# Kernel optimization log

Measured on AMD Instinct MI355X. Metric: run time of the kernel, lower is better.

## Reference

```python
"""Hybrid decoder layer: parallel forgetting-attention (FoX) and sliding-window GQA with attention sinks + ALiBi,
merged by per-channel sigmoid gates (Griffin-style), Mamba-style SiLU gate per branch, adaLN conditioning,
DeepNorm post-normalisation.

Inputs:  x (BATCH, SEQ, D_MODEL) float32, c (BATCH, D_MODEL) float32, per-layer parameters with leading DEPTH axis.
Output:  (BATCH, SEQ, D_MODEL).
"""
import jax, jax.numpy as jnp
from jax import lax
import numpy as np

D_MODEL = 2048
BATCH = 1
SEQ = 8192
DEPTH = 1

FOX_HEADS = 8
FOX_HEAD_DIM = 128
FOX_WIDTH = FOX_HEADS * FOX_HEAD_DIM
SWA_Q_HEADS = 16
SWA_KV_HEADS = 4
SWA_HEAD_DIM = 64
SWA_GROUP = SWA_Q_HEADS // SWA_KV_HEADS
SWA_WIDTH = SWA_Q_HEADS * SWA_HEAD_DIM
SWA_KV_WIDTH = SWA_KV_HEADS * SWA_HEAD_DIM
WINDOW = 128
Q_BLOCK = 128
LN_EPS = 1e-5
NEG_INF = -1e30
DEEPNORM_ALPHA = (2.0 * DEPTH) ** 0.25
DEEPNORM_BETA = (8.0 * DEPTH) ** -0.25

_SPLIT_SIZES = (FOX_WIDTH, FOX_WIDTH, FOX_WIDTH, FOX_HEADS,
                SWA_WIDTH, SWA_KV_WIDTH, SWA_KV_WIDTH,
                FOX_WIDTH, SWA_WIDTH,
                D_MODEL, D_MODEL)
IN_WIDTH = sum(_SPLIT_SIZES)
SPLIT_IDX = tuple(int(v) for v in np.cumsum(_SPLIT_SIZES)[:-1])


def _layer_norm(x):
    xf = x.astype(jnp.float32)
    mu = jnp.mean(xf, axis=-1, keepdims=True)
    var = jnp.mean(jnp.square(xf - mu), axis=-1, keepdims=True)
    return ((xf - mu) * lax.rsqrt(var + LN_EPS)).astype(x.dtype)


def _forgetting_attention(q, k, v, fgate_logit, b_f):
    B, S, H, Dh = q.shape
    log_f = jax.nn.log_sigmoid(fgate_logit.astype(jnp.float32) + b_f.astype(jnp.float32))
    cum = jnp.cumsum(log_f, axis=1)
    cum_k = cum.transpose(0, 2, 1)[:, :, None, :]
    nb = S // Q_BLOCK
    qb = q.reshape(B, nb, Q_BLOCK, H, Dh).transpose(1, 0, 2, 3, 4)
    cqb = cum.reshape(B, nb, Q_BLOCK, H).transpose(1, 0, 2, 3)
    qpos = jnp.arange(S, dtype=jnp.int32).reshape(nb, Q_BLOCK)
    kpos = jnp.arange(S, dtype=jnp.int32)
    scale = Dh ** -0.5

    def block(args):
        qi, ci, pi = args
        s = jnp.einsum('bqhd,bkhd->bhqk', qi, k).astype(jnp.float32) * scale
        s = s + ci.transpose(0, 2, 1)[..., None] - cum_k
        mask = kpos[None, :] <= pi[:, None]
        s = jnp.where(mask[None, None], s, NEG_INF)
        p = jax.nn.softmax(s, axis=-1).astype(v.dtype)
        return jnp.einsum('bhqk,bkhd->bqhd', p, v)

    out = lax.map(block, (qb, cqb, qpos))
    return out.transpose(1, 0, 2, 3, 4).reshape(B, S, H * Dh)


def _sliding_window_attention(q, k, v, sinks):
    B, S, HQ, d = q.shape
    nb = S // WINDOW
    qb = q.reshape(B, nb, WINDOW, SWA_KV_HEADS, SWA_GROUP, d)
    kb = k.reshape(B, nb, WINDOW, SWA_KV_HEADS, d)
    vb = v.reshape(B, nb, WINDOW, SWA_KV_HEADS, d)
    pad = ((0, 0), (1, 0), (0, 0), (0, 0), (0, 0))
    kk = jnp.concatenate([jnp.pad(kb, pad)[:, :-1], kb], axis=2)
    vv = jnp.concatenate([jnp.pad(vb, pad)[:, :-1], vb], axis=2)
    s = jnp.einsum('bnqhgd,bnkhd->bnhgqk', qb, kk).astype(jnp.float32) * (d ** -0.5)
    i = jnp.arange(WINDOW, dtype=jnp.int32)[:, None]
    j = jnp.arange(2 * WINDOW, dtype=jnp.int32)[None, :]
    dist = (i - j + WINDOW)
    n = jnp.arange(nb, dtype=jnp.int32)[:, None, None]
    kpos_abs = n * WINDOW - WINDOW + j[None]
    valid = (dist[None] >= 0) & (dist[None] < WINDOW) & (kpos_abs >= 0)
    slopes = 2.0 ** (-8.0 * (jnp.arange(HQ, dtype=jnp.float32) + 1.0) / HQ)
    slopes = slopes.reshape(SWA_KV_HEADS, SWA_GROUP)
    s = s - slopes[:, :, None, None] * dist.astype(jnp.float32)
    s = jnp.where(valid[None, :, None, None], s, NEG_INF)
    sink = jnp.broadcast_to(sinks.astype(jnp.float32).reshape(SWA_KV_HEADS, SWA_GROUP)[:, :, None, None],
                            s.shape[:-1] + (1,))
    p = jax.nn.softmax(jnp.concatenate([s, sink], axis=-1), axis=-1)[..., :-1].astype(v.dtype)
    out = jnp.einsum('bnhgqk,bnkhd->bnqhgd', p, vv)
    return out.reshape(B, S, HQ * d)


def setup_inputs(seed: int = 0) -> dict:
    key = jax.random.key(seed)
    ks = jax.random.split(key, 13)
    f32 = jnp.float32
    nrm = lambda k, shape, s: jax.random.normal(k, shape, f32) * s
    x = nrm(ks[0], (BATCH, SEQ, D_MODEL), 1.0)
    c = nrm(ks[1], (BATCH, D_MODEL), 1.0)
    w_ada = nrm(ks[2], (DEPTH, D_MODEL, 3 * D_MODEL), 0.5 * D_MODEL ** -0.5)
    b_ada = nrm(ks[3], (DEPTH, 3 * D_MODEL), 0.02)
    w_in = nrm(ks[4], (DEPTH, D_MODEL, IN_WIDTH), D_MODEL ** -0.5)
    b_f = jnp.linspace(2.0, 7.0, FOX_HEADS, dtype=f32)[None, :] + nrm(ks[5], (DEPTH, FOX_HEADS), 0.1)
    attn_sinks = nrm(ks[6], (DEPTH, SWA_Q_HEADS), 1.0)
    w_br_fox = nrm(ks[7], (DEPTH, FOX_WIDTH, D_MODEL), DEEPNORM_BETA * FOX_WIDTH ** -0.5)
    w_br_swa = nrm(ks[8], (DEPTH, SWA_WIDTH, D_MODEL), DEEPNORM_BETA * SWA_WIDTH ** -0.5)
    w_out = nrm(ks[9], (DEPTH, D_MODEL, D_MODEL), DEEPNORM_BETA * D_MODEL ** -0.5)
    ln_g = 1.0 + nrm(ks[10], (DEPTH, D_MODEL), 0.02)
    ln_b = nrm(ks[11], (DEPTH, D_MODEL), 0.02)
    return {"x": x, "c": c, "w_ada": w_ada, "b_ada": b_ada, "w_in": w_in, "b_f": b_f,
            "attn_sinks": attn_sinks, "w_br_fox": w_br_fox, "w_br_swa": w_br_swa,
            "w_out": w_out, "ln_g": ln_g, "ln_b": ln_b}


def reference(x, c, w_ada, b_ada, w_in, b_f, attn_sinks, w_br_fox, w_br_swa, w_out, ln_g, ln_b):
    B, S, D = x.shape
    for l in range(DEPTH):
        ada = c @ w_ada[l] + b_ada[l]
        shift, scale, gate = jnp.split(ada, 3, axis=-1)
        h = _layer_norm(x) * (1.0 + scale[:, None, :]) + shift[:, None, :]
        proj = h @ w_in[l]
        (fq, fk, fv, flog, sq, sk, sv, g_fox, g_swa, m_fox, m_swa) = jnp.split(proj, SPLIT_IDX, axis=-1)
        o_fox = _forgetting_attention(fq.reshape(B, S, FOX_HEADS, FOX_HEAD_DIM),
                                      fk.reshape(B, S, FOX_HEADS, FOX_HEAD_DIM),
                                      fv.reshape(B, S, FOX_HEADS, FOX_HEAD_DIM),
                                      flog, b_f[l])
        o_swa = _sliding_window_attention(sq.reshape(B, S, SWA_Q_HEADS, SWA_HEAD_DIM),
                                          sk.reshape(B, S, SWA_KV_HEADS, SWA_HEAD_DIM),
                                          sv.reshape(B, S, SWA_KV_HEADS, SWA_HEAD_DIM),
                                          attn_sinks[l])
        y_fox = (o_fox * jax.nn.silu(g_fox)) @ w_br_fox[l]
        y_swa = (o_swa * jax.nn.silu(g_swa)) @ w_br_swa[l]
        merged = jax.nn.sigmoid(m_fox) * y_fox + jax.nn.sigmoid(m_swa) * y_swa
        sub = merged @ w_out[l]
        z = DEEPNORM_ALPHA * x + gate[:, None, :] * sub
        x = _layer_norm(z) * ln_g[l] + ln_b[l]
    return x
```

## Files before the change

kernel.hip:

```cpp
#include <hip/hip_runtime.h>
#include <hip/hip_cooperative_groups.h>
#include <cstdio>
#include <cstdint>
#include <cmath>
namespace cg = cooperative_groups;
namespace pg8 {
#define PG8_LAS __attribute__((address_space(3)))
typedef unsigned short bf16_t;
typedef short bf16x8 __attribute__((ext_vector_type(8)));
typedef float f32x4 __attribute__((ext_vector_type(4)));
typedef unsigned u32x4 __attribute__((ext_vector_type(4)));
constexpr int BM = 256, BK = 64, HALF = 128, HTB = HALF * BK * 2  , STAGE_BYTES = 8 * HTB, NXCD = 8, WGM = 8;

__host__ __device__ __forceinline__ int lds_byte(int r, int c) { const int st = (r >> 4) * 2 + (c >> 5), rr = r & 15, cc = c & 31, ob = rr * 64 + cc * 2; return st * 1024 + (ob ^ (((ob >> 9) & 1) << 5)); }
__host__ __device__ __forceinline__ void stage_rc(int b, int& R, int& C) { const int st = b / 1024, sb = b % 1024, swz = sb ^ (((sb >> 9) & 1) << 5); R = (st >> 1) * 16 + swz / 64; C = (st & 1) * 32 + (swz % 64) / 2; }
__host__ __device__ __forceinline__ int perm32(int rho) { const int n = rho >> 4, i = rho & 15; return 8 * (i >> 2) + 4 * n + (i & 3); }

struct Unit { int pm, pn; };
struct Gemm { const bf16_t* A; const bf16_t* Bt; int M, N, K; };

struct StaticOrder {
    int nM, nN, nwg, G, c;
    __host__ __device__ void init(int M, int N, int G_, int c_) { nM = M / BM; nN = N / BM; nwg = nM * nN; G = G_; c = c_; }
    __host__ __device__ bool next(int i, Unit& u) const {
// ... 2 lines not shown
        const int nig = WGM * nN, gid = wgid / nig, fm = gid * WGM, gsz = (nM - fm) < WGM ? (nM - fm) : WGM;
        u.pm = fm + ((wgid % nig) % gsz); u.pn = (wgid % nig) / gsz; return true;
    }
    __device__ __forceinline__ void a_ready(const Unit&) const {}
    __device__ __forceinline__ void done(const Unit&) const {}
};

__device__ __forceinline__ unsigned cvt_pk_bf16(float lo, float hi) { unsigned r; asm volatile("v_cvt_pk_bf16_f32 %0, %1, %2" : "=v"(r) : "v"(lo), "v"(hi)); return r; }
typedef float f32x2 __attribute__((ext_vector_type(2)));

typedef unsigned u32x4e __attribute__((ext_vector_type(4)));
__device__ __forceinline__ float bf_lo(unsigned w) { return __builtin_bit_cast(float, w << 16); }
__device__ __forceinline__ float bf_hi(unsigned w) { return __builtin_bit_cast(float, w & 0xffff0000u); }
__device__ __forceinline__ float sigmoidf_fast(float x) { return __builtin_amdgcn_rcpf(1.0f + __builtin_amdgcn_exp2f(-1.4426950408889634f * x)); }
constexpr int LDP = 10752;
constexpr int SEQ_ = 8192;
constexpr size_t R_FQ = 0, R_FK = (size_t)SEQ_ * 1024, R_FV = (size_t)2 * SEQ_ * 1024, R_SQ = (size_t)3 * SEQ_ * 1024, R_SK = (size_t)4 * SEQ_ * 1024, R_SV = R_SK + (size_t)SEQ_ * 256,
                 R_GF = R_SV + (size_t)SEQ_ * 256, R_GS = R_GF + (size_t)SEQ_ * 1024, R_MF = R_GS + (size_t)SEQ_ * 1024, R_MS = R_MF + (size_t)SEQ_ * 2048;
constexpr int C_FQ = 0, C_FK = 1024, C_FV = 2048, C_SQ = 3072, C_SK = 4096, C_SV = 4352, C_GF = 4608, C_GS = 5632, C_MF = 6656, C_MS = 8704;
constexpr float QS_FOX = 0.08838834764831845f * 1.4426950408889634f;
constexpr float QS_SWA = 0.125f * 1.4426950408889634f;

struct EpiProj {
    static constexpr bool PERM = true, AFTER_DRAIN = false;
    bf16_t* O;
    __device__ __forceinline__ void operator()(const f32x4 (&acc)[2][2][4][2], const Unit& u, int wr, int wc, int fr, int fq) const {
        const int pn = u.pn;
        int mode = 0; float sc = 1.f;
        size_t boff; int c0, rs, hsh;
        if (pn < 12) { const int t = pn >> 2; boff = (size_t)t * SEQ_ * 1024; c0 = t * 1024; rs = 128; hsh = 7; if (t == 0) sc = QS_FOX; }
        else if (pn < 16) { boff = (size_t)3 * SEQ_ * 1024; c0 = 3072; rs = 64; hsh = 6; sc = QS_SWA; }
        else if (pn < 18) { boff = (size_t)4 * SEQ_ * 1024 + (size_t)(pn - 16) * SEQ_ * 256; c0 = 4096 + (pn - 16) * 256; rs = 64; hsh = 6; }
        else if (pn < 26) { const int t = (pn - 18) >> 2; boff = (size_t)4 * SEQ_ * 1024 + (size_t)SEQ_ * 512 + (size_t)t * SEQ_ * 1024; c0 = 4608 + t * 1024; rs = 1024; hsh = 31; mode = 1; }
        else { const int t = (pn - 26) >> 3; boff = (size_t)6 * SEQ_ * 1024 + (size_t)SEQ_ * 512 + (size_t)t * SEQ_ * 2048; c0 = 6656 + t * 2048; rs = 2048; hsh = 31; mode = 2; }
        const int row0 = u.pm * BM + wr * 64 + fr; const int crel0 = pn * BM + wc * 32 + 8 * fq - c0;
#pragma unroll
        for (int bj = 0; bj < 2; ++bj) { const int crel = crel0 + bj * HALF;
            const int head = (hsh == 31) ? 0 : (crel >> hsh), d = (hsh == 31) ? crel : (crel & ((1 << hsh) - 1));
            bf16_t* colp = O + boff + (size_t)head * SEQ_ * rs + d;
#pragma unroll
            for (int ai = 0; ai < 2; ++ai)
#pragma unroll
                for (int m = 0; m < 4; ++m) { f32x4 v0 = acc[ai][bj][m][0], v1 = acc[ai][bj][m][1];
                    if (mode == 0) { v0 = v0 * sc; v1 = v1 * sc; }
                    else {
#pragma unroll
                        for (int e = 0; e < 4; ++e) { const float s0 = sigmoidf_fast(v0[e]), s1 = sigmoidf_fast(v1[e]); v0[e] = (mode == 1) ? v0[e] * s0 : s0; v1[e] = (mode == 1) ? v1[e] * s1 : s1; }
                    }
                    u32x4e w; w.x = cvt_pk_bf16(v0[0], v0[1]); w.y = cvt_pk_bf16(v0[2], v0[3]); w.z = cvt_pk_bf16(v1[0], v1[1]); w.w = cvt_pk_bf16(v1[2], v1[3]);
                    *(u32x4e*)(colp + (size_t)(row0 + ai * HALF + m * 16) * rs) = w; } }
    }
};
struct EpiPartial {
    static constexpr bool PERM = true, AFTER_DRAIN = false;
    float* part; const bf16_t* sig;
    __device__ __forceinline__ void operator()(const f32x4 (&acc)[2][2][4][2], const Unit& u, int wr, int wc, int fr, int fq) const {
        const int row0 = u.pm * BM + wr * 64 + fr; const int col0 = u.pn * BM + wc * 32 + 8 * fq;
#pragma unroll
        for (int ai = 0; ai < 2; ++ai)
#pragma unroll
            for (int m = 0; m < 4; ++m) { const size_t r = (size_t)(row0 + ai * HALF + m * 16);
#pragma unroll
                for (int bj = 0; bj < 2; ++bj) { const int c = col0 + bj * HALF;
                    const u32x4e s = *(const u32x4e*)(sig + r * 2048 + c);
                    f32x4 v0 = acc[ai][bj][m][0], v1 = acc[ai][bj][m][1];
                    v0[0] *= bf_lo(s.x); v0[1] *= bf_hi(s.x); v0[2] *= bf_lo(s.y); v0[3] *= bf_hi(s.y);
                    v1[0] *= bf_lo(s.z); v1[1] *= bf_hi(s.z); v1[2] *= bf_lo(s.w); v1[3] *= bf_hi(s.w);
                    float* p = part + r * 2048 + c; *(f32x4*)p = v0; *(f32x4*)(p + 4) = v1; }
                asm volatile("" ::: "memory"); }
    }
};
struct EpiMerge {
    static constexpr bool PERM = true, AFTER_DRAIN = false;
    const float* part; const bf16_t* sig; bf16_t* O;
    __device__ __forceinline__ void operator()(const f32x4 (&acc)[2][2][4][2], const Unit& u, int wr, int wc, int fr, int fq) const {
        const int row0 = u.pm * BM + wr * 64 + fr; const int col0 = u.pn * BM + wc * 32 + 8 * fq;
#pragma unroll
        for (int ai = 0; ai < 2; ++ai)
#pragma unroll
            for (int m = 0; m < 4; ++m) { const size_t r = (size_t)(row0 + ai * HALF + m * 16);
#pragma unroll
                for (int bj = 0; bj < 2; ++bj) { const int c = col0 + bj * HALF;
                    const u32x4e s = *(const u32x4e*)(sig + r * 2048 + c);
                    const float* p = part + r * 2048 + c; const f32x4 p0 = *(const f32x4*)p, p1 = *(const f32x4*)(p + 4);
                    f32x4 v0 = acc[ai][bj][m][0], v1 = acc[ai][bj][m][1];
                    v0[0] = p0[0] + v0[0] * bf_lo(s.x); v0[1] = p0[1] + v0[1] * bf_hi(s.x); v0[2] = p0[2] + v0[2] * bf_lo(s.y); v0[3] = p0[3] + v0[3] * bf_hi(s.y);
                    v1[0] = p1[0] + v1[0] * bf_lo(s.z); v1[1] = p1[1] + v1[1] * bf_hi(s.z); v1[2] = p1[2] + v1[2] * bf_lo(s.w); v1[3] = p1[3] + v1[3] * bf_hi(s.w);
                    u32x4e w; w.x = cvt_pk_bf16(v0[0], v0[1]); w.y = cvt_pk_bf16(v0[2], v0[3]); w.z = cvt_pk_bf16(v1[0], v1[1]); w.w = cvt_pk_bf16(v1[2], v1[3]);
                    *(u32x4e*)(O + r * 2048 + c) = w; }
                asm volatile("" ::: "memory"); }
    }
};
struct EpiZ {
    static constexpr bool PERM = true, AFTER_DRAIN = false;
    const float* x; const float* gate; float* z; float alpha;
    __device__ __forceinline__ void operator()(const f32x4 (&acc)[2][2][4][2], const Unit& u, int wr, int wc, int fr, int fq) const {
        const int row0 = u.pm * BM + wr * 64 + fr; const int col0 = u.pn * BM + wc * 32 + 8 * fq;
#pragma unroll
        for (int bj = 0; bj < 2; ++bj) { const int c = col0 + bj * HALF;
            const f32x4 g0 = *(const f32x4*)(gate + c), g1 = *(const f32x4*)(gate + c + 4);
#pragma unroll
            for (int ai = 0; ai < 2; ++ai)
#pragma unroll
                for (int m = 0; m < 4; ++m) { const size_t r = (size_t)(row0 + ai * HALF + m * 16);
                    const float* xp = x + r * 2048 + c; const f32x4 x0 = *(const f32x4*)xp, x1 = *(const f32x4*)(xp + 4);
                    const f32x4 v0 = x0 * alpha + g0 * acc[ai][bj][m][0], v1 = x1 * alpha + g1 * acc[ai][bj][m][1];
                    float* zp = z + r * 2048 + c; *(f32x4*)zp = v0; *(f32x4*)(zp + 4) = v1;
                    asm volatile("" ::: "memory"); } }
    }
};

template <class Epi, class Sched, bool ALIGN_EPI = false, bool SP2 = false>
__device__ __forceinline__ void gemm_phase(PG8_LAS unsigned char* lds, const Gemm g, const Sched& S, const Epi& E) {
    const int tid = threadIdx.x, wid = __builtin_amdgcn_readfirstlane(tid >> 6), lane = tid & 63, wr = wid >> 2, wc = wid & 3, fr = lane & 15, fq = lane >> 4;
    const int K = g.K, nt = K / BK;
    unsigned voffA[2], voffB[2];
#pragma unroll
// ... 27 lines not shown
            for (int m = 0; m < 4; ++m)
#pragma unroll
                for (int n = 0; n < 2; ++n) acc[a][b][m][n] = (f32x4){0.f, 0.f, 0.f, 0.f};
    bf16x8 At[4][2], B0[2][2], B1[2][2];
    const char* cA = (const char*)g.A + (size_t)cur.pm * tstep; const char* cB = (const char*)g.Bt + (size_t)cur.pn * tstep;
    S.a_ready(cur);
    if constexpr (SP2) {
        PG8_STAGE(PG8_SB(0, 0), cB, voffB); PG8_STAGE(PG8_SB(0, 1), cB + hstep, voffB); PG8_STAGE(PG8_SA(0, 0), cA, voffA); PG8_STAGE(PG8_SA(0, 1), cA + hstep, voffA);
        if (wr == 1) PG8_BAR;
        PG8_WAIT_V(2); PG8_BAR;
        PG8_STAGE(PG8_SB(1, 0), cB + kstep, voffB); PG8_STAGE(PG8_SA(1, 0), cA + kstep, voffA); PG8_STAGE(PG8_SB(1, 1), cB + hstep + kstep, voffB);
        PG8_WAIT_V(6); PG8_BAR;
    } else {
        PG8_STAGE(PG8_SB(0, 0), cB, voffB); PG8_STAGE(PG8_SA(0, 0), cA, voffA); PG8_STAGE(PG8_SB(0, 1), cB + hstep, voffB); PG8_STAGE(PG8_SA(0, 1), cA + hstep, voffA);
        if (wr == 1) PG8_BAR;
        PG8_WAIT_V(4); PG8_BAR;
        PG8_STAGE(PG8_SB(1, 0), cB + kstep, voffB); PG8_STAGE(PG8_SA(1, 0), cA + kstep, voffA); PG8_STAGE(PG8_SB(1, 1), cB + hstep + kstep, voffB);
        PG8_WAIT_V(6); PG8_BAR;
    }
    for (;;) {
        const bool has_next = S.next(ui + 1, nxt);
        const char* nA = has_next ? (const char*)g.A + (size_t)nxt.pm * tstep : cA; const char* nB = has_next ? (const char*)g.Bt + (size_t)nxt.pn * tstep : cB;
        for (int t = 0; t < nt; t += 2) {
            const bool last = (t == nt - 2);
            const char* a1 = cA + (size_t)(t + 1) * kstep;
            const char* a2 = last ? nA : cA + (size_t)(t + 2) * kstep; const char* b2 = last ? nB : cB + (size_t)(t + 2) * kstep;
            const char* a3 = a2 + kstep; const char* b3 = b2 + kstep;
            if (last && has_next) S.a_ready(nxt);
            if constexpr (SP2) {
            PG8_LDB(B0, 0, 0); PG8_LDB(B1, 0, 1); PG8_SCHED; PG8_LDA(At, 0, 0); PG8_STAGE(PG8_SA(1, 1), a1 + hstep, voffA);
            PG8_WAIT_V(8); PG8_WAIT_L(0); PG8_BAR; PG8_MMA(0, 0, At, B0); PG8_MMA(0, 1, At, B1); PG8_BAR; PG8_SCHED;
            PG8_LDA(At, 0, 1); PG8_STAGE(PG8_SB(0, 0), b2, voffB); PG8_STAGE(PG8_SB(0, 1), b2 + hstep, voffB); PG8_STAGE(PG8_SA(0, 0), a2, voffA);
            PG8_WAIT_V(8); PG8_WAIT_L(0); PG8_BAR; PG8_MMA(1, 0, At, B0); PG8_MMA(1, 1, At, B1); PG8_BAR; PG8_SCHED;
            PG8_LDB(B0, 1, 0); PG8_LDB(B1, 1, 1); PG8_SCHED; PG8_LDA(At, 1, 0); PG8_STAGE(PG8_SA(0, 1), a2 + hstep, voffA);
            PG8_WAIT_V(8); PG8_WAIT_L(0); PG8_BAR; PG8_MMA(0, 0, At, B0); PG8_MMA(0, 1, At, B1); PG8_BAR; PG8_SCHED;
            PG8_LDA(At, 1, 1); PG8_STAGE(PG8_SB(1, 0), b3, voffB); PG8_STAGE(PG8_SB(1, 1), b3 + hstep, voffB); PG8_STAGE(PG8_SA(1, 0), a3, voffA);
            PG8_WAIT_V(8); PG8_WAIT_L(0); PG8_BAR; PG8_MMA(1, 0, At, B0); PG8_MMA(1, 1, At, B1); PG8_BAR; PG8_SCHED;
            } else {
            PG8_LDB(B0, 0, 0); PG8_SCHED; PG8_LDA(At, 0, 0); PG8_STAGE(PG8_SA(1, 1), a1 + hstep, voffA);
            PG8_WAIT_L(8); PG8_BAR; PG8_WAIT_L(0); PG8_MMA(0, 0, At, B0); PG8_BAR; PG8_SCHED;
            PG8_LDB(B1, 0, 1); PG8_STAGE(PG8_SB(0, 0), b2, voffB);
            PG8_BAR; PG8_WAIT_L(0); PG8_MMA(0, 1, At, B1); PG8_BAR;
            PG8_LDA(At, 0, 1); PG8_STAGE(PG8_SA(0, 0), a2, voffA);
            PG8_BAR; PG8_WAIT_L(0); PG8_MMA(1, 0, At, B0); PG8_BAR; PG8_SCHED;
            PG8_STAGE(PG8_SB(0, 1), b2 + hstep, voffB);
            PG8_WAIT_V(6); PG8_BAR; PG8_MMA(1, 1, At, B1); PG8_BAR;
// ... 69 lines not shown
constexpr size_t WS_AF = 264 * MiB;
constexpr size_t WS_AS = 280 * MiB;
constexpr size_t WS_END = 296 * MiB;
constexpr size_t WS_SCR = 296 * MiB;

constexpr int LDS_BYTES = 147456, LDS_MISC_OFF = LDS_BYTES - 64;

__device__ __forceinline__ unsigned f2bf(float f) { unsigned u = __builtin_bit_cast(unsigned, f); return (u + 0x7fffu + ((u >> 16) & 1u)) >> 16; }
__device__ __forceinline__ unsigned pk2(float lo, float hi) { return f2bf(lo) | (f2bf(hi) << 16); }
__device__ __forceinline__ float bf2f(bf16 v) { return __builtin_bit_cast(float, (unsigned)v << 16); }
__device__ __forceinline__ float wave_sum(float v) {
#pragma unroll
    for (int o = 1; o < 64; o <<= 1) v += __shfl_xor(v, o);
    return v;
}
__device__ __forceinline__ float wave_max(float v) {
#pragma unroll
    for (int o = 1; o < 64; o <<= 1) v = fmaxf(v, __shfl_xor(v, o));
    return v;
}

struct Args { const float* in[12]; float* out; unsigned char* ws; int ph_lo, ph_hi, var, pad; };

__device__ __forceinline__ void p0_transpose_item(const float* W, int K, int ldw, int N, bf16* WT, LAS float* scr, int item, int lane) {
    const int nblk = N / 32, kb = item / nblk, nb = item % nblk, k0 = 64 * kb, n0 = 32 * nb;
#pragma unroll 8
    for (int i = 0; i < 32; ++i) { const int kk = 2 * i + (lane >> 5); scr[kk * 33 + (lane & 31)] = W[(size_t)(k0 + kk) * ldw + n0 + (lane & 31)]; }
    LDS_WAIT(); asm volatile("" ::: "memory");
    const int c = lane & 7;
#pragma unroll
    for (int j = 0; j < 4; ++j) { const int n = (lane >> 3) + 8 * j; const LAS float* s = scr + (8 * c) * 33 + n;
        v4u o; o.x = pk2(s[0 * 33], s[1 * 33]); o.y = pk2(s[2 * 33], s[3 * 33]); o.z = pk2(s[4 * 33], s[5 * 33]); o.w = pk2(s[6 * 33], s[7 * 33]);
        *(v4u*)(WT + (size_t)(n0 + n) * K + k0 + 8 * c) = o; }
    LDS_WAIT(); asm volatile("" ::: "memory");
}

__device__ __forceinline__ void phase0(const Args& a, LAS unsigned char* lds) {
    const int tid = threadIdx.x, lane = tid & 63, wave = tid >> 6, G = gridDim.x;
    const float* c = a.in[1]; const float* w_ada = a.in[2]; const float* b_ada = a.in[3];
    float* ada = (float*)(a.ws + WS_ADA);
    LAS float* red = (LAS float*)lds;
    for (int cb = blockIdx.x; cb < 256; cb += G) {
        const int c4 = tid % 6, ks = tid / 6;
        f32x4 acc = {0.f, 0.f, 0.f, 0.f};
        if (ks < 85) {
            for (int k = ks; k < DM; k += 85) { const f32x4 w = *(const f32x4*)(w_ada + (size_t)k * 6144 + 24 * cb + 4 * c4); acc += w * c[k]; }
            *(LAS f32x4*)(red + ks * 24 + 4 * c4) = acc;
        }
        __syncthreads();
        if (tid < 24) { float s = 0.f; for (int i = 0; i < 85; ++i) s += red[i * 24 + tid]; ada[24 * cb + tid] = s + b_ada[24 * cb + tid]; }
        __syncthreads();
    }
    LAS float* scr = (LAS float*)(lds + wave * 16384);
    const int gw = blockIdx.x * NWAVES + wave, NGW = G * NWAVES;
    const float* w_in = a.in[4];
    constexpr int I_A = (DM / 64) * (3072 / 32), I_B = (DM / 64) * (7680 / 32), I_F = (1024 / 64) * (DM / 32), I_O = (DM / 64) * (DM / 32);
    constexpr int NITEMS = I_A + I_B + 2 * I_F + I_O;
    bf16* win_t = (bf16*)(a.ws + WS_WIN_T);
    for (int it = gw; it < NITEMS; it += NGW) {
        int r = it;
        if (r < I_A) { p0_transpose_item(w_in, DM, NIN, 3072, win_t, scr, r, lane); continue; } r -= I_A;
        if (r < I_B) { p0_transpose_item(w_in + 3080, DM, NIN, 7680, win_t + (size_t)3072 * DM, scr, r, lane); continue; } r -= I_B;
        if (r < I_F) { p0_transpose_item(a.in[7], 1024, DM, DM, (bf16*)(a.ws + WS_WBF_T), scr, r, lane); continue; } r -= I_F;
        if (r < I_F) { p0_transpose_item(a.in[8], 1024, DM, DM, (bf16*)(a.ws + WS_WBS_T), scr, r, lane); continue; } r -= I_F;
        p0_transpose_item(a.in[9], DM, DM, DM, (bf16*)(a.ws + WS_WOUT_T), scr, r, lane);
    }
}

__device__ __forceinline__ void phase1(const Args& a, LAS unsigned char* lds) {
    const int tid = threadIdx.x, lane = tid & 63, wave = tid >> 6, G = gridDim.x;
    const float* x = a.in[0]; const float* w_in = a.in[4]; const float* b_f = a.in[5];
    const float* ada = (const float*)(a.ws + WS_ADA);
    bf16* H = (bf16*)(a.ws + WS_H);
    float* logf_ = (float*)(a.ws + WS_LOGF);
    LAS f32x4* w8 = (LAS f32x4*)lds;
    for (int i = tid; i < 4096; i += NTHREADS) { const int k = i >> 1, half = i & 1; const int l = (k >> 2) & 63, e = k & 3, j = k >> 8;
        w8[((half * 4 + e) * 8 + j) * 64 + l] = *(const f32x4*)(w_in + (size_t)k * NIN + 3072 + 4 * half); }
    __syncthreads();
    const int gw = blockIdx.x * NWAVES + wave, NGW = G * NWAVES;
    for (int m = gw; m < SEQ; m += NGW) {
        const f32x4* xr = (const f32x4*)(x + (size_t)m * DM) + lane;
        f32x4 v[8]; float s = 0.f;
#pragma unroll
        for (int j = 0; j < 8; ++j) { v[j] = xr[64 * j]; s += (v[j].x + v[j].y) + (v[j].z + v[j].w); }
        const float mean = wave_sum(s) * (1.f / DM); float s2 = 0.f;
#pragma unroll
        for (int j = 0; j < 8; ++j) { v[j] = v[j] - mean; s2 += (v[j].x * v[j].x + v[j].y * v[j].y) + (v[j].z * v[j].z + v[j].w * v[j].w); }
        const float rstd = 1.f / sqrtf(wave_sum(s2) * (1.f / DM) + LN_EPS);
// ... 25 lines not shown
    float* dst = (float*)(a.ws + WS_CUM) + (size_t)h * SEQ + 16 * tid;
    LAS float* tot = (LAS float*)lds;
    float v[16];
#pragma unroll
    for (int i = 0; i < 4; ++i) { const f32x4 t = *((const f32x4*)src + i); v[4 * i] = t.x; v[4 * i + 1] = t.y; v[4 * i + 2] = t.z; v[4 * i + 3] = t.w; }
#pragma unroll
    for (int i = 1; i < 16; ++i) v[i] += v[i - 1];
    tot[tid] = v[15];
    __syncthreads();
    float base = 0.f;
    for (int i = 0; i < tid; ++i) base += tot[i];
#pragma unroll
    for (int i = 0; i < 4; ++i) { f32x4 t = {v[4 * i] + base, v[4 * i + 1] + base, v[4 * i + 2] + base, v[4 * i + 3] + base}; *((f32x4*)dst + i) = t; }
    __syncthreads();
}

template <bool FOX>
__device__ __forceinline__ void naive_attn(const Args& a, LAS unsigned char* lds) {
    constexpr int D = FOX ? 128 : 64, NH = FOX ? 8 : 16;
    const int tid = threadIdx.x, lane = tid & 63, wave = tid >> 6, G = gridDim.x;
    const bf16* P = (const bf16*)(a.ws + WS_PROJ);
    const float* cum = (const float*)(a.ws + WS_CUM);
    const float* sinks = a.in[6];
    bf16* O = (bf16*)(a.ws + (FOX ? WS_AF : WS_AS));
    LAS float* qs = (LAS float*)(lds + wave * 1024);
    LAS float* ps = qs + 128;
    const int gw = blockIdx.x * NWAVES + wave, NGW = G * NWAVES;
    for (int row = gw; row < SEQ * NH; row += NGW) {
        const int t = row / NH, h = row % NH;
        const bf16* Qr = P + (FOX ? pg8::R_FQ : pg8::R_SQ) + ((size_t)h * SEQ + t) * D;
        const bf16* Kb = P + (FOX ? pg8::R_FK + (size_t)h * SEQ * D : pg8::R_SK + (size_t)(h >> 2) * SEQ * D);
        const bf16* Vb = P + (FOX ? pg8::R_FV + (size_t)h * SEQ * D : pg8::R_SV + (size_t)(h >> 2) * SEQ * D);
        const bf16* Gr = P + (FOX ? pg8::R_GF : pg8::R_GS) + (size_t)t * 1024 + h * D;
        if (FOX) { qs[2 * lane] = bf2f(Qr[2 * lane]); qs[2 * lane + 1] = bf2f(Qr[2 * lane + 1]); }
        else qs[lane] = bf2f(Qr[lane]);
        LDS_WAIT();
        const float Ft = FOX ? cum[h * SEQ + t] : 0.f;
        const float slope2 = FOX ? 0.f : exp2f(-8.0f * (float)(h + 1) / 16.0f) * LOG2E;
        const int lo = FOX ? 0 : (t - 127 > 0 ? t - 127 : 0);
        float mrun = NEG_BIG, l = 0.f, o0 = 0.f, o1 = 0.f;
        for (int s0 = lo; s0 <= t; s0 += 64) {
            const int s = s0 + lane; const bool valid = s <= t;
            float xv = NEG_BIG;
            if (valid) { const bf16* kr = Kb + (size_t)s * D; float dot = 0.f;
                for (int d = 0; d < D; d += 8) { const v4u kk = *(const v4u*)(kr + d);
                    dot += qs[d] * pg8::bf_lo(kk.x) + qs[d + 1] * pg8::bf_hi(kk.x) + qs[d + 2] * pg8::bf_lo(kk.y) + qs[d + 3] * pg8::bf_hi(kk.y)
                         + qs[d + 4] * pg8::bf_lo(kk.z) + qs[d + 5] * pg8::bf_hi(kk.z) + qs[d + 6] * pg8::bf_lo(kk.w) + qs[d + 7] * pg8::bf_hi(kk.w); }
                xv = FOX ? dot + (Ft - cum[h * SEQ + s]) * LOG2E : dot - slope2 * (float)(t - s); }
            const float mx = wave_max(xv), mnew = fmaxf(mrun, mx), alpha = exp2f(mrun - mnew);
            const float p = valid ? exp2f(xv - mnew) : 0.f;
            l = l * alpha + wave_sum(p); o0 *= alpha; o1 *= alpha; mrun = mnew;
            ps[lane] = p; LDS_WAIT();
            const int nj = (t - s0 + 1) < 64 ? (t - s0 + 1) : 64;
            for (int j = 0; j < nj; ++j) { const float pj = ps[j]; const bf16* vr = Vb + (size_t)(s0 + j) * D;
                if (FOX) { const unsigned vv = *(const unsigned*)(vr + 2 * lane); o0 += pj * pg8::bf_lo(vv); o1 += pj * pg8::bf_hi(vv); }
                else o0 += pj * bf2f(vr[lane]); }
            LDS_WAIT();
        }
        if (!FOX) l += exp2f(sinks[h] * LOG2E - mrun);
        const float inv = 1.f / l;
        if (FOX) { const unsigned gg = *(const unsigned*)(Gr + 2 * lane);
            *(unsigned*)(O + (size_t)t * 1024 + h * D + 2 * lane) = pk2(o0 * inv * pg8::bf_lo(gg), o1 * inv * pg8::bf_hi(gg)); }
        else O[(size_t)t * 1024 + h * D + lane] = (bf16)f2bf(o0 * inv * bf2f(Gr[lane]));
    }
}

__device__ __forceinline__ void phase_ln_out(const Args& a) {
    const int tid = threadIdx.x, lane = tid & 63, wave = tid >> 6, G = gridDim.x;
    const float* lng = a.in[10]; const float* lnb = a.in[11];
    const int gw = blockIdx.x * NWAVES + wave, NGW = G * NWAVES;
    for (int m = gw; m < SEQ; m += NGW) {
        f32x4* zr = (f32x4*)(a.out + (size_t)m * DM) + lane;
        f32x4 v[8]; float s = 0.f;
#pragma unroll
        for (int j = 0; j < 8; ++j) { v[j] = zr[64 * j]; s += (v[j].x + v[j].y) + (v[j].z + v[j].w); }
        const float mean = wave_sum(s) * (1.f / DM); float s2 = 0.f;
#pragma unroll
        for (int j = 0; j < 8; ++j) { v[j] = v[j] - mean; s2 += (v[j].x * v[j].x + v[j].y * v[j].y) + (v[j].z * v[j].z + v[j].w * v[j].w); }
        const float rstd = 1.f / sqrtf(wave_sum(s2) * (1.f / DM) + LN_EPS);
#pragma unroll
        for (int j = 0; j < 8; ++j) { const f32x4 g = *((const f32x4*)lng + lane + 64 * j), b = *((const f32x4*)lnb + lane + 64 * j); zr[64 * j] = v[j] * rstd * g + b; }
    }
}

#define XB_TMO      128
#define XB_XCNT(j)  (256  + 64 * (j))
// ... 215 lines not shown
    }
    LAS float* mg = (LAS float*)lds + rg * (66 * 64) + lane;
    if (g == 1) {
#pragma unroll
        for (int db = 0; db < C::NDB; ++db)
#pragma unroll
            for (int i = 0; i < 16; ++i) mg[(db * 16 + i) * 64] = oT[db][i];
        mg[64 * 64] = m; mg[65 * 64] = l;
    }
    __syncthreads();
    if (g == 0) {
        const float m1 = mg[64 * 64], l1 = mg[65 * 64], mt = fmaxf(m, m1), a0 = __builtin_amdgcn_exp2f(m - mt), a1 = __builtin_amdgcn_exp2f(m1 - mt);
        const float inv = 1.0f / xor32_sum(a0 * l + a1 * l1);
        const float s0 = a0 * inv, s1 = a1 * inv;
#pragma unroll
        for (int db = 0; db < C::NDB; ++db)
#pragma unroll
            for (int g4 = 0; g4 < 4; ++g4) { const int d = 32 * db + 8 * g4 + 4 * hh;
                asm volatile("" ::: "memory");
                const v2u gg = *(const v2u*)(Pg + (size_t)tq * 1024 + d);
                const float o0 = (s0 * oT[db][4 * g4] + s1 * mg[(db * 16 + 4 * g4) * 64]) * pg8::bf_lo(gg.x), o1 = (s0 * oT[db][4 * g4 + 1] + s1 * mg[(db * 16 + 4 * g4 + 1) * 64]) * pg8::bf_hi(gg.x);
                const float o2 = (s0 * oT[db][4 * g4 + 2] + s1 * mg[(db * 16 + 4 * g4 + 2) * 64]) * pg8::bf_lo(gg.y), o3 = (s0 * oT[db][4 * g4 + 3] + s1 * mg[(db * 16 + 4 * g4 + 3) * 64]) * pg8::bf_hi(gg.y);
                v2u w; w.x = cvtpk(o0, o1); w.y = cvtpk(o2, o3);
                *(v2u*)(O + (size_t)tq * 1024 + hd * 128 + d) = w; }
    }
    __syncthreads();
}

__device__ __forceinline__ void swa_unit(const Args& a, LAS unsigned char* lds, int nb, int hp) {
    typedef AC<false> C;
    const int tid = threadIdx.x, lane = tid & 63, wave = __builtin_amdgcn_readfirstlane(tid >> 6), rg = wave & 3, g = wave >> 2;
    const int r = lane & 31, hh = lane >> 5;
    const int head = 2 * hp + g, kvh = hp >> 1;
    const bf16* P = (const bf16*)(a.ws + WS_PROJ);
    const bf16* Pq = P + pg8::R_SQ + (size_t)head * SEQ * 64; const bf16* Pk = P + pg8::R_SK + (size_t)kvh * SEQ * 64; const bf16* Pv = P + pg8::R_SV + (size_t)kvh * SEQ * 64; const bf16* Pg = P + pg8::R_GS + head * 64;
    bf16* O = (bf16*)(a.ws + WS_AS);
    const int q0 = 128 * nb, tq = q0 + 32 * rg + r;
    const float slope2 = exp2f(-8.0f * (float)(head + 1) / 16.0f) * LOG2E;
    bf16x8 qf[C::NDS];
#pragma unroll
    for (int ds = 0; ds < C::NDS; ++ds) qf[ds] = *(const bf16x8*)(Pq + (size_t)tq * C::D + ds * 16 + hh * 8);
    f32x16 oT[C::NDB];
#pragma unroll
    for (int db = 0; db < C::NDB; ++db)
#pragma unroll
        for (int i = 0; i < 16; ++i) oT[db][i] = 0.f;
    float m = -1e20f, l = 0.f;
    const unsigned lds0 = (unsigned)(uintptr_t)lds;
    const int sfirst = nb > 0 ? nb - 1 : 0;
    dma_step<false>(Pk, Pv, 128 * sfirst, lds0, wave, lane);
    WAIT_ALL_BAR();
#pragma unroll
    for (int ds = 0; ds < C::NDS; ++ds) asm volatile("" : "+v"(qf[ds]));
    for (int s = sfirst; s <= nb; ++s) {
        const int cur = ((s - sfirst) & 1) * C::BUF, nxt = C::BUF - cur;
        if (s < nb) dma_step<false>(Pk, Pv, 128 * (s + 1), lds0 + nxt, wave, lane);
#pragma unroll 1
        for (int jt = 0; jt < 2; ++jt)
        { bf16x8 pf[2][2];
            if (attn_tileA<false>(lds + cur + C::OFF_K + 64 * jt * C::ROWB, nullptr, qf, oT, m, l, pf, 128 * s + 64 * jt, q0 + 32 * rg, lane, slope2))
                attn_tileB<false>(lds + cur + C::OFF_V + 64 * jt * C::ROWB, oT, pf, lane); }
        WAIT_ALL_BAR();
    }
    const float inv = 1.0f / (xor32_sum(l) + __builtin_amdgcn_exp2f(a.in[6][head] * LOG2E - m));
#pragma unroll
    for (int db = 0; db < C::NDB; ++db)
#pragma unroll
        for (int g4 = 0; g4 < 4; ++g4) { const int d = 32 * db + 8 * g4 + 4 * hh;
            const v2u gg = *(const v2u*)(Pg + (size_t)tq * 1024 + d);
            const float o0 = oT[db][4 * g4] * inv * pg8::bf_lo(gg.x), o1 = oT[db][4 * g4 + 1] * inv * pg8::bf_hi(gg.x), o2 = oT[db][4 * g4 + 2] * inv * pg8::bf_lo(gg.y), o3 = oT[db][4 * g4 + 3] * inv * pg8::bf_hi(gg.y);
            v2u w; w.x = cvtpk(o0, o1); w.y = cvtpk(o2, o3);
            *(v2u*)(O + (size_t)tq * 1024 + head * 64 + d) = w; }
}

#ifndef ATTN_FOX_FAST
#define ATTN_FOX_FAST 1
#endif
#ifndef ATTN_SWA_FAST
#define ATTN_SWA_FAST 1
#endif
__device__ __forceinline__ void phase_attn(const Args& a, LAS unsigned char* lds) {
    const int G = gridDim.x;
#if ATTN_FOX_FAST
    for (int p = blockIdx.x; p < 256; p += G) { const int hd = p & 7, j = p >> 3;
#pragma unroll 1
        for (int k = 0; k < 2; ++k) fox_unit(a, lds, hd, k ? j : 63 - j); }
#else
    naive_attn<true>(a, lds);
#endif
    __syncthreads();
#if ATTN_SWA_FAST
    for (int u = blockIdx.x; u < 512; u += G) { const int hp = u & 7, nb = u >> 3; swa_unit(a, lds, nb, hp); }
#else
    naive_attn<false>(a, lds);
#endif
// ... 9 lines not shown
    unsigned char* ws = args.ws;
    volatile LAS unsigned* misc = (volatile LAS unsigned*)(lds + LDS_MISC_OFF);
    if (threadIdx.x < 16) misc[threadIdx.x] = 0u;
    __syncthreads();
    XcdBarrier bar; bar.bar = (unsigned*)(ws + WS_BAR); bar.x = 0; bar.st = misc;
    if (one) bar = xcd_barrier_post((unsigned*)(ws + WS_BAR), misc);
#define IN(k) (lo <= (k) && (k) < hi)
#define SEAM_CG() do { if (one) grid.sync(); } while (0)
#define SEAM() do { if (one) xcd_barrier(bar); } while (0)
    SEAM_CG();
    if (IN(0)) { phase0(args, lds); SEAM(); }
    if (IN(1)) { phase1(args, lds); SEAM(); }
    if (IN(2)) {
        if (blockIdx.x < 8) scan_head(args, lds, blockIdx.x);
        pg8::Gemm g{(const pg8::bf16_t*)(ws + WS_H), (const pg8::bf16_t*)(ws + WS_WIN_T), SEQ, LDP, DM};
        pg8::StaticOrder S; S.init(SEQ, LDP, gridDim.x, (int)blockIdx.x);
        pg8::EpiProj E{(pg8::bf16_t*)(ws + WS_PROJ)};
        pg8::gemm_phase<pg8::EpiProj, pg8::StaticOrder, true, true>(lds, g, S, E);
        SEAM();
    }
    if (IN(3)) { phase_attn(args, lds); SEAM(); }
    if (IN(4)) {
        pg8::StaticOrder S; S.init(SEQ, DM, gridDim.x, (int)blockIdx.x);
        { pg8::Gemm g{(const pg8::bf16_t*)(ws + WS_AF), (const pg8::bf16_t*)(ws + WS_WBF_T), SEQ, DM, 1024};
          pg8::EpiPartial E{args.out, (const pg8::bf16_t*)(ws + WS_PROJ) + pg8::R_MF};
          pg8::gemm_phase<pg8::EpiPartial, pg8::StaticOrder, true, true>(lds, g, S, E); }
        __syncthreads();
        { pg8::Gemm g{(const pg8::bf16_t*)(ws + WS_AS), (const pg8::bf16_t*)(ws + WS_WBS_T), SEQ, DM, 1024};
          pg8::EpiMerge E{args.out, (const pg8::bf16_t*)(ws + WS_PROJ) + pg8::R_MS, (pg8::bf16_t*)(ws + WS_H)};
          pg8::gemm_phase<pg8::EpiMerge, pg8::StaticOrder, true, true>(lds, g, S, E); }
        SEAM();
    }
    if (IN(5)) {
        pg8::StaticOrder S; S.init(SEQ, DM, gridDim.x, (int)blockIdx.x);
        pg8::Gemm g{(const pg8::bf16_t*)(ws + WS_H), (const pg8::bf16_t*)(ws + WS_WOUT_T), SEQ, DM, DM};
        pg8::EpiZ E{args.in[0], (const float*)(ws + WS_ADA) + 2 * DM, args.out, DN_ALPHA};
        pg8::gemm_phase<pg8::EpiZ, pg8::StaticOrder, true, true>(lds, g, S, E);
        SEAM();
    }
    if (IN(6)) { phase_ln_out(args); }
#undef IN
#undef SEAM
#undef SEAM_CG
}

#ifndef MK_N_LAUNCHES
#define MK_N_LAUNCHES 1
#endif
extern "C" void kernel_launch(void* const* d_in, const int* in_sizes, int n_in, void* d_out, int out_size, void* d_ws, size_t ws_size, hipStream_t stream) {
    static int grid = 0;
    if (grid == 0) {
        if (n_in != 12 || out_size != SEQ * DM || ws_size < WS_END) { fprintf(stderr, "kernel_launch: unexpected shapes (n_in %d out %d ws %zu)\n", n_in, out_size, ws_size); grid = -1; return; }
        int dev = 0, cus = 0, per_cu = 0;
// ... 30 lines not shown
```

Baseline: 844.5 us.

## Fuse the two branch GEMMs into one K=2048 GEMM with a mid-K gate rescale

The FoX and SWA attention outputs are now written interleaved into one 2048-wide buffer, and the two branch weight transposes are concatenated along K. The merge then runs as a single GEMM. Halfway through K, a hook rescales the accumulator by sig_fox/sig_swa, and the epilogue multiplies by sig_swa. This removes the fp32 partial-sum write and read-back and one GEMM pass with its pipeline fill. In exchange it adds a per-element division by a bf16 sigmoid gate, clamped at 1e-30, which can lose precision when that gate is tiny.

```diff
diff --git a/kernel.hip b/kernel.hip
--- a/kernel.hip
+++ b/kernel.hip
@@ -48,7 +48,7 @@
 constexpr float QS_SWA = 0.125f * 1.4426950408889634f;
 
 struct EpiProj {
-    static constexpr bool PERM = true, AFTER_DRAIN = false;
+    static constexpr bool PERM = true, AFTER_DRAIN = false, MIDHOOK = false;
     bf16_t* O;
     __device__ __forceinline__ void operator()(const f32x4 (&acc)[2][2][4][2], const Unit& u, int wr, int wc, int fr, int fq) const {
         const int pn = u.pn;
@@ -78,7 +78,7 @@
     }
 };
 struct EpiPartial {
-    static constexpr bool PERM = true, AFTER_DRAIN = false;
+    static constexpr bool PERM = true, AFTER_DRAIN = false, MIDHOOK = false;
     float* part; const bf16_t* sig;
     __device__ __forceinline__ void operator()(const f32x4 (&acc)[2][2][4][2], const Unit& u, int wr, int wc, int fr, int fq) const {
         const int row0 = u.pm * BM + wr * 64 + fr; const int col0 = u.pn * BM + wc * 32 + 8 * fq;
@@ -97,7 +97,7 @@
     }
 };
 struct EpiMerge {
-    static constexpr bool PERM = true, AFTER_DRAIN = false;
+    static constexpr bool PERM = true, AFTER_DRAIN = false, MIDHOOK = false;
     const float* part; const bf16_t* sig; bf16_t* O;
     __device__ __forceinline__ void operator()(const f32x4 (&acc)[2][2][4][2], const Unit& u, int wr, int wc, int fr, int fq) const {
         const int row0 = u.pm * BM + wr * 64 + fr; const int col0 = u.pn * BM + wc * 32 + 8 * fq;
@@ -117,8 +117,45 @@
                 asm volatile("" ::: "memory"); }
     }
 };
+struct EpiMerge2 {
+    static constexpr bool PERM = true, AFTER_DRAIN = false, MIDHOOK = true;
+    const bf16_t* sig1; const bf16_t* sig2; bf16_t* O;
+    __device__ __forceinline__ void mid(f32x4 (&acc)[2][2][4][2], const Unit& u, int wr, int wc, int fr, int fq) const {
+        int row0 = u.pm * BM + wr * 64 + fr, col0 = u.pn * BM + wc * 32 + 8 * fq; asm volatile("" : "+v"(row0), "+v"(col0));
+#pragma unroll
+        for (int ai = 0; ai < 2; ++ai)
+#pragma unroll
+            for (int m = 0; m < 4; ++m) { const size_t ro = (size_t)(row0 + ai * HALF + m * 16) * 2048 + col0;
+#pragma unroll
+                for (int bj = 0; bj < 2; ++bj)
+#pragma unroll
+                    for (int n = 0; n < 2; ++n) {
+                        const unsigned long long a = *(const unsigned long long*)(sig1 + ro + bj * HALF + 4 * n), b = *(const unsigned long long*)(sig2 + ro + bj * HALF + 4 * n);
+                        const unsigned a0 = (unsigned)a, a1 = (unsigned)(a >> 32), b0 = (unsigned)b, b1 = (unsigned)(b >> 32);
+                        f32x4 v = acc[ai][bj][m][n];
+                        v[0] *= bf_lo(a0) * __builtin_amdgcn_rcpf(fmaxf(bf_lo(b0), 1e-30f)); v[1] *= bf_hi(a0) * __builtin_amdgcn_rcpf(fmaxf(bf_hi(b0), 1e-30f));
+                        v[2] *= bf_lo(a1) * __builtin_amdgcn_rcpf(fmaxf(bf_lo(b1), 1e-30f)); v[3] *= bf_hi(a1) * __builtin_amdgcn_rcpf(fmaxf(bf_hi(b1), 1e-30f));
+                        acc[ai][bj][m][n] = v;
+                        asm volatile("" ::: "memory"); } }
+    }
+    __device__ __forceinline__ void operator()(const f32x4 (&acc)[2][2][4][2], const Unit& u, int wr, int wc, int fr, int fq) const {
+        int row0 = u.pm * BM + wr * 64 + fr, col0 = u.pn * BM + wc * 32 + 8 * fq; asm volatile("" : "+v"(row0), "+v"(col0));
+#pragma unroll
+        for (int ai = 0; ai < 2; ++ai)
+#pragma unroll
+            for (int m = 0; m < 4; ++m) { const size_t r = (size_t)(row0 + ai * HALF + m * 16);
+#pragma unroll
+                for (int bj = 0; bj < 2; ++bj) { const int c = col0 + bj * HALF;
+                    const u32x4e b = *(const u32x4e*)(sig2 + r * 2048 + c);
+                    f32x4 v0 = acc[ai][bj][m][0], v1 = acc[ai][bj][m][1];
+                    u32x4e w; w.x = cvt_pk_bf16(v0[0] * bf_lo(b.x), v0[1] * bf_hi(b.x)); w.y = cvt_pk_bf16(v0[2] * bf_lo(b.y), v0[3] * bf_hi(b.y));
+                    w.z = cvt_pk_bf16(v1[0] * bf_lo(b.z), v1[1] * bf_hi(b.z)); w.w = cvt_pk_bf16(v1[2] * bf_lo(b.w), v1[3] * bf_hi(b.w));
+                    *(u32x4e*)(O + r * 2048 + c) = w; }
+                asm volatile("" ::: "memory"); }
+    }
+};
 struct EpiZ {
-    static constexpr bool PERM = true, AFTER_DRAIN = false;
+    static constexpr bool PERM = true, AFTER_DRAIN = false, MIDHOOK = false;
     const float* x; const float* gate; float* z; float alpha;
     __device__ __forceinline__ void operator()(const f32x4 (&acc)[2][2][4][2], const Unit& u, int wr, int wc, int fr, int fq) const {
         const int row0 = u.pm * BM + wr * 64 + fr; const int col0 = u.pn * BM + wc * 32 + 8 * fq;
@@ -192,6 +229,7 @@
         const bool has_next = S.next(ui + 1, nxt);
         const char* nA = has_next ? (const char*)g.A + (size_t)nxt.pm * tstep : cA; const char* nB = has_next ? (const char*)g.Bt + (size_t)nxt.pn * tstep : cB;
         for (int t = 0; t < nt; t += 2) {
+            if constexpr (Epi::MIDHOOK) { if (t == (nt >> 1)) E.mid(acc, cur, wr, wc, fr, fq); }
             const bool last = (t == nt - 2);
             const char* a1 = cA + (size_t)(t + 1) * kstep;
             const char* a2 = last ? nA : cA + (size_t)(t + 2) * kstep; const char* b2 = last ? nB : cB + (size_t)(t + 2) * kstep;
@@ -307,7 +345,7 @@
 
 struct Args { const float* in[12]; float* out; unsigned char* ws; int ph_lo, ph_hi, var, pad; };
 
-__device__ __forceinline__ void p0_transpose_item(const float* W, int K, int ldw, int N, bf16* WT, LAS float* scr, int item, int lane) {
+__device__ __forceinline__ void p0_transpose_item(const float* W, int K, int ldw, int N, bf16* WT, int ldt, LAS float* scr, int item, int lane) {
     const int nblk = N / 32, kb = item / nblk, nb = item % nblk, k0 = 64 * kb, n0 = 32 * nb;
 #pragma unroll 8
     for (int i = 0; i < 32; ++i) { const int kk = 2 * i + (lane >> 5); scr[kk * 33 + (lane & 31)] = W[(size_t)(k0 + kk) * ldw + n0 + (lane & 31)]; }
@@ -316,7 +354,7 @@
 #pragma unroll
     for (int j = 0; j < 4; ++j) { const int n = (lane >> 3) + 8 * j; const LAS float* s = scr + (8 * c) * 33 + n;
         v4u o; o.x = pk2(s[0 * 33], s[1 * 33]); o.y = pk2(s[2 * 33], s[3 * 33]); o.z = pk2(s[4 * 33], s[5 * 33]); o.w = pk2(s[6 * 33], s[7 * 33]);
-        *(v4u*)(WT + (size_t)(n0 + n) * K + k0 + 8 * c) = o; }
+        *(v4u*)(WT + (size_t)(n0 + n) * ldt + k0 + 8 * c) = o; }
     LDS_WAIT(); asm volatile("" ::: "memory");
 }
 
@@ -344,11 +382,11 @@
     bf16* win_t = (bf16*)(a.ws + WS_WIN_T);
     for (int it = gw; it < NITEMS; it += NGW) {
         int r = it;
-        if (r < I_A) { p0_transpose_item(w_in, DM, NIN, 3072, win_t, scr, r, lane); continue; } r -= I_A;
-        if (r < I_B) { p0_transpose_item(w_in + 3080, DM, NIN, 7680, win_t + (size_t)3072 * DM, scr, r, lane); continue; } r -= I_B;
-        if (r < I_F) { p0_transpose_item(a.in[7], 1024, DM, DM, (bf16*)(a.ws + WS_WBF_T), scr, r, lane); continue; } r -= I_F;
-        if (r < I_F) { p0_transpose_item(a.in[8], 1024, DM, DM, (bf16*)(a.ws + WS_WBS_T), scr, r, lane); continue; } r -= I_F;
-        p0_transpose_item(a.in[9], DM, DM, DM, (bf16*)(a.ws + WS_WOUT_T), scr, r, lane);
+        if (r < I_A) { p0_transpose_item(w_in, DM, NIN, 3072, win_t, DM, scr, r, lane); continue; } r -= I_A;
+        if (r < I_B) { p0_transpose_item(w_in + 3080, DM, NIN, 7680, win_t + (size_t)3072 * DM, DM, scr, r, lane); continue; } r -= I_B;
+        if (r < I_F) { p0_transpose_item(a.in[7], 1024, DM, DM, (bf16*)(a.ws + WS_WBF_T), DM, scr, r, lane); continue; } r -= I_F;
+        if (r < I_F) { p0_transpose_item(a.in[8], 1024, DM, DM, (bf16*)(a.ws + WS_WBF_T) + 1024, DM, scr, r, lane); continue; } r -= I_F;
+        p0_transpose_item(a.in[9], DM, DM, DM, (bf16*)(a.ws + WS_WOUT_T), DM, scr, r, lane);
     }
 }
 
@@ -420,7 +458,7 @@
     const bf16* P = (const bf16*)(a.ws + WS_PROJ);
     const float* cum = (const float*)(a.ws + WS_CUM);
     const float* sinks = a.in[6];
-    bf16* O = (bf16*)(a.ws + (FOX ? WS_AF : WS_AS));
+    bf16* O = (bf16*)(a.ws + WS_AF) + (FOX ? 0 : 1024);
     LAS float* qs = (LAS float*)(lds + wave * 1024);
     LAS float* ps = qs + 128;
     const int gw = blockIdx.x * NWAVES + wave, NGW = G * NWAVES;
@@ -458,8 +496,8 @@
         if (!FOX) l += exp2f(sinks[h] * LOG2E - mrun);
         const float inv = 1.f / l;
         if (FOX) { const unsigned gg = *(const unsigned*)(Gr + 2 * lane);
-            *(unsigned*)(O + (size_t)t * 1024 + h * D + 2 * lane) = pk2(o0 * inv * pg8::bf_lo(gg), o1 * inv * pg8::bf_hi(gg)); }
-        else O[(size_t)t * 1024 + h * D + lane] = (bf16)f2bf(o0 * inv * bf2f(Gr[lane]));
+            *(unsigned*)(O + (size_t)t * 2048 + h * D + 2 * lane) = pk2(o0 * inv * pg8::bf_lo(gg), o1 * inv * pg8::bf_hi(gg)); }
+        else O[(size_t)t * 2048 + h * D + lane] = (bf16)f2bf(o0 * inv * bf2f(Gr[lane]));
     }
 }
 
@@ -721,7 +759,7 @@
                 const float o0 = (s0 * oT[db][4 * g4] + s1 * mg[(db * 16 + 4 * g4) * 64]) * pg8::bf_lo(gg.x), o1 = (s0 * oT[db][4 * g4 + 1] + s1 * mg[(db * 16 + 4 * g4 + 1) * 64]) * pg8::bf_hi(gg.x);
                 const float o2 = (s0 * oT[db][4 * g4 + 2] + s1 * mg[(db * 16 + 4 * g4 + 2) * 64]) * pg8::bf_lo(gg.y), o3 = (s0 * oT[db][4 * g4 + 3] + s1 * mg[(db * 16 + 4 * g4 + 3) * 64]) * pg8::bf_hi(gg.y);
                 v2u w; w.x = cvtpk(o0, o1); w.y = cvtpk(o2, o3);
-                *(v2u*)(O + (size_t)tq * 1024 + hd * 128 + d) = w; }
+                *(v2u*)(O + (size_t)tq * 2048 + hd * 128 + d) = w; }
     }
     __syncthreads();
 }
@@ -733,7 +771,7 @@
     const int head = 2 * hp + g, kvh = hp >> 1;
     const bf16* P = (const bf16*)(a.ws + WS_PROJ);
     const bf16* Pq = P + pg8::R_SQ + (size_t)head * SEQ * 64; const bf16* Pk = P + pg8::R_SK + (size_t)kvh * SEQ * 64; const bf16* Pv = P + pg8::R_SV + (size_t)kvh * SEQ * 64; const bf16* Pg = P + pg8::R_GS + head * 64;
-    bf16* O = (bf16*)(a.ws + WS_AS);
+    bf16* O = (bf16*)(a.ws + WS_AF);
     const int q0 = 128 * nb, tq = q0 + 32 * rg + r;
     const float slope2 = exp2f(-8.0f * (float)(head + 1) / 16.0f) * LOG2E;
     bf16x8 qf[C::NDS];
@@ -769,7 +807,7 @@
             const v2u gg = *(const v2u*)(Pg + (size_t)tq * 1024 + d);
             const float o0 = oT[db][4 * g4] * inv * pg8::bf_lo(gg.x), o1 = oT[db][4 * g4 + 1] * inv * pg8::bf_hi(gg.x), o2 = oT[db][4 * g4 + 2] * inv * pg8::bf_lo(gg.y), o3 = oT[db][4 * g4 + 3] * inv * pg8::bf_hi(gg.y);
             v2u w; w.x = cvtpk(o0, o1); w.y = cvtpk(o2, o3);
-            *(v2u*)(O + (size_t)tq * 1024 + head * 64 + d) = w; }
+            *(v2u*)(O + (size_t)tq * 2048 + 1024 + head * 64 + d) = w; }
 }
 
 #ifndef ATTN_FOX_FAST
@@ -825,13 +863,9 @@
     if (IN(3)) { phase_attn(args, lds); SEAM(); }
     if (IN(4)) {
         pg8::StaticOrder S; S.init(SEQ, DM, gridDim.x, (int)blockIdx.x);
-        { pg8::Gemm g{(const pg8::bf16_t*)(ws + WS_AF), (const pg8::bf16_t*)(ws + WS_WBF_T), SEQ, DM, 1024};
-          pg8::EpiPartial E{args.out, (const pg8::bf16_t*)(ws + WS_PROJ) + pg8::R_MF};
-          pg8::gemm_phase<pg8::EpiPartial, pg8::StaticOrder, true, true>(lds, g, S, E); }
-        __syncthreads();
-        { pg8::Gemm g{(const pg8::bf16_t*)(ws + WS_AS), (const pg8::bf16_t*)(ws + WS_WBS_T), SEQ, DM, 1024};
-          pg8::EpiMerge E{args.out, (const pg8::bf16_t*)(ws + WS_PROJ) + pg8::R_MS, (pg8::bf16_t*)(ws + WS_H)};
-          pg8::gemm_phase<pg8::EpiMerge, pg8::StaticOrder, true, true>(lds, g, S, E); }
+        pg8::Gemm g{(const pg8::bf16_t*)(ws + WS_AF), (const pg8::bf16_t*)(ws + WS_WBF_T), SEQ, DM, DM};
+        pg8::EpiMerge2 E{(const pg8::bf16_t*)(ws + WS_PROJ) + pg8::R_MF, (const pg8::bf16_t*)(ws + WS_PROJ) + pg8::R_MS, (pg8::bf16_t*)(ws + WS_H)};
+        pg8::gemm_phase<pg8::EpiMerge2, pg8::StaticOrder, true, true>(lds, g, S, E);
         SEAM();
     }
     if (IN(5)) {
```

New measurement: 833.8 us. About the same (-1.3%).
